# Kernel tuning notes

Measured on AMD Instinct MI355X. Metric: run time of the kernel, lower is better.

## Reference

```python
import jax, jax.numpy as jnp
from jax import lax
import numpy as np

D_MODEL = 1024
BATCH = 4
SEQ = 8192
DEPTH = 2

HGRN_HEADS = 4
HGRN_DK = D_MODEL // (2 * HGRN_HEADS)
HGRN_DV = D_MODEL // (2 * HGRN_HEADS)
RET_HEADS = 4
RET_DK = D_MODEL // (2 * RET_HEADS)
RET_DV = D_MODEL // (2 * RET_HEADS)
LIN_CHUNK = 64
EVEN_COLS = [HGRN_HEADS * HGRN_DK, HGRN_HEADS * HGRN_DK, HGRN_HEADS * HGRN_DV, HGRN_HEADS * HGRN_DV,
             RET_HEADS * RET_DK, RET_HEADS * RET_DK, RET_HEADS * RET_DV, RET_HEADS * RET_DV]
EVEN_MIX_OUT = HGRN_HEADS * HGRN_DV + RET_HEADS * RET_DV

NSA_HD = 64
NSA_HEADS = D_MODEL // NSA_HD
NSA_KV_GROUPS = 2
CMP_BLOCK = 32
CMP_STRIDE = 16
SLC_BLOCK = 64
SLC_TOPN = 16
WINDOW = 512
Q_BLOCK = 128
KVW = NSA_KV_GROUPS * NSA_HD
ODD_COLS = [NSA_HEADS * NSA_HD, KVW, KVW, KVW, KVW, KVW, KVW, 3 * NSA_HEADS]

FFN_HIDDEN = ((8 * D_MODEL // 3 + 255) // 256) * 256
N_EVEN = (DEPTH + 1) // 2
N_ODD = DEPTH // 2
RMS_EPS = 1e-6
NEG_INF = -1e30
FORCE_SCORE = 1e9


def rmsnorm(x, g):
    xf = x.astype(jnp.float32)
    y = xf * lax.rsqrt(jnp.mean(xf * xf, axis=-1, keepdims=True) + RMS_EPS)
    return (y * g.astype(jnp.float32)).astype(x.dtype)


def split_cols(a, sizes):
    return jnp.split(a, np.cumsum(sizes)[:-1].tolist(), axis=-1)


def to_chunks(a, c):
    b, t, h, d = a.shape
    return a.reshape(b, t // c, c, h, d).transpose(1, 0, 3, 2, 4)


def from_chunks(a):
    n, b, h, c, d = a.shape
    return a.transpose(1, 0, 3, 2, 4).reshape(b, n * c, h, d)


def hgrn2_chunked(q, k, v, log_f):
    b_, t_, h_, dk = q.shape
    dv = v.shape[-1]
    c = LIN_CHUNK
    causal = jnp.tril(jnp.ones((c, c), dtype=bool))[:, :, None]

    def step(state, inp):
        qi, ki, vi, gi = inp
        cum = jnp.cumsum(gi, axis=2)
        diff = cum[:, :, :, None, :] - cum[:, :, None, :, :]
        decay = jnp.exp(jnp.where(causal, diff, NEG_INF))
        attn = jnp.einsum('bhid,bhjd,bhijd->bhij', qi, ki, decay)
        out = jnp.einsum('bhij,bhjv->bhiv', attn, vi) + jnp.einsum('bhid,bhdv->bhiv', qi * jnp.exp(cum), state)
        last = cum[:, :, -1:, :]
        state = jnp.exp(last[:, :, 0, :])[..., None] * state + jnp.einsum('bhjd,bhjv->bhdv', ki * jnp.exp(last - cum), vi)
        return state, out

    s0 = jnp.zeros((b_, h_, dk, dv), jnp.float32)
    xs = tuple(to_chunks(a.astype(jnp.float32), c) for a in (q, k, v, log_f))
    _, o = lax.scan(step, s0, xs)
    return from_chunks(o)


def retention_chunked(q, k, v, log_gamma):
    b_, t_, h_, dk = q.shape
    dv = v.shape[-1]
    c = LIN_CHUNK
    pos = jnp.arange(c, dtype=jnp.float32)
    rel = pos[:, None] - pos[None, :]
    decay = jnp.where(rel[None] >= 0, jnp.exp(jnp.maximum(rel, 0.0)[None] * log_gamma[:, None, None]), 0.0)
    q_decay = jnp.exp((pos + 1.0)[None, :] * log_gamma[:, None])[..., None]
    k_decay = jnp.exp((c - 1.0 - pos)[None, :] * log_gamma[:, None])[..., None]
    chunk_decay = jnp.exp(c * log_gamma)[:, None, None]

    def step(state, inp):
        qi, ki, vi = inp
        attn = jnp.einsum('bhid,bhjd->bhij', qi, ki) * decay
        out = jnp.einsum('bhij,bhjv->bhiv', attn, vi) + jnp.einsum('bhid,bhdv->bhiv', qi * q_decay, state)
        state = chunk_decay * state + jnp.einsum('bhjd,bhjv->bhdv', ki * k_decay, vi)
        return state, out

    s0 = jnp.zeros((b_, h_, dk, dv), jnp.float32)
    xs = tuple(to_chunks(a.astype(jnp.float32), c) for a in (q, k, v))
    _, o = lax.scan(step, s0, xs)
    return from_chunks(o)


def even_mixer(h, w_in, lower_bound, hgrn_norm, ret_norm, w_out):
    b_, t_, _ = h.shape
    hq, hf, hi, hg, rq, rk, rv, rg = split_cols(h @ w_in, EVEN_COLS)
    heads = lambda a, n: a.reshape(b_, t_, n, -1)
    f = lower_bound + (1.0 - lower_bound) * jax.nn.sigmoid(hf.astype(jnp.float32))
    o_h = hgrn2_chunked(heads(jax.nn.silu(hq), HGRN_HEADS), heads(1.0 - f, HGRN_HEADS),
                        heads(hi, HGRN_HEADS), heads(jnp.log(f), HGRN_HEADS))
    o_h = rmsnorm(o_h, hgrn_norm) * jax.nn.silu(heads(hg, HGRN_HEADS).astype(jnp.float32))
    log_gamma = jnp.log(1.0 - jnp.exp2(-5.0 - jnp.arange(RET_HEADS, dtype=jnp.float32)))
    o_r = retention_chunked(heads(rq, RET_HEADS), heads(rk, RET_HEADS) * (RET_DK ** -0.5),
                            heads(rv, RET_HEADS), log_gamma)
    o_r = rmsnorm(o_r, ret_norm) * jax.nn.silu(heads(rg, RET_HEADS).astype(jnp.float32))
    o = jnp.concatenate([o_h.reshape(b_, t_, -1), o_r.reshape(b_, t_, -1)], axis=-1)
    return o.astype(h.dtype) @ w_out


def alibi_slopes(n):
    return jnp.exp2(-8.0 * jnp.arange(1, n + 1, dtype=jnp.float32) / n)


def compress_blocks(k, pos_emb, w1, w2):
    b_, t_, g_, d = k.shape
    r = CMP_BLOCK // CMP_STRIDE
    ch = k.reshape(b_, t_ // CMP_STRIDE, CMP_STRIDE, g_, d)
    nc = t_ // CMP_STRIDE - r + 1
    blocks = jnp.concatenate([ch[:, j:j + nc] for j in range(r)], axis=2)
    blocks = blocks + pos_emb[None, None, :, None, :]
    flat = blocks.transpose(0, 1, 3, 2, 4).reshape(b_, nc, g_, CMP_BLOCK * d)
    return jax.nn.silu(flat @ w1) @ w2


def cmp_to_slc_overlap(nc, ns):
    c0 = jnp.arange(nc) * CMP_STRIDE
    s0 = jnp.arange(ns) * SLC_BLOCK
    lo = jnp.maximum(c0[:, None], s0[None, :])
    hi = jnp.minimum(c0[:, None] + CMP_BLOCK, s0[None, :] + SLC_BLOCK)
    return (jnp.maximum(hi - lo, 0) / CMP_BLOCK).astype(jnp.float32)


def odd_mixer(h, w_in, cmp_pos_k, cmp_pos_v, cmp_w1_k, cmp_w2_k, cmp_w1_v, cmp_w2_v, w_out):
    b_, t_, _ = h.shape
    H, G, d = NSA_HEADS, NSA_KV_GROUPS, NSA_HD
    R = H // G
    q, kc, vc, ks, vs, kw, vw, gl = split_cols(h @ w_in, ODD_COLS)
    q = q.reshape(b_, t_, H, d) * (d ** -0.5)
    kvh = lambda a: a.reshape(b_, t_, G, d)
    k_cmp = compress_blocks(kvh(kc), cmp_pos_k, cmp_w1_k, cmp_w2_k)
    v_cmp = compress_blocks(kvh(vc), cmp_pos_v, cmp_w1_v, cmp_w2_v)
    nc = k_cmp.shape[1]
    ns = t_ // SLC_BLOCK
    n_sel = min(SLC_TOPN, ns)
    overlap = cmp_to_slc_overlap(nc, ns)
    c_end = jnp.arange(nc) * CMP_STRIDE + CMP_BLOCK - 1
    k_sb = kvh(ks).reshape(b_, ns, SLC_BLOCK, G, d).transpose(0, 3, 1, 2, 4)
    v_sb = kvh(vs).reshape(b_, ns, SLC_BLOCK, G, d).transpose(0, 3, 1, 2, 4)
    kw_pad = jnp.pad(kvh(kw), ((0, 0), (WINDOW, 0), (0, 0), (0, 0)))
    vw_pad = jnp.pad(kvh(vw), ((0, 0), (WINDOW, 0), (0, 0), (0, 0)))
    slopes = alibi_slopes(H).reshape(G, R)
    gates = jax.nn.sigmoid(gl.astype(jnp.float32)).reshape(b_, t_, H, 3)
    gather = jax.vmap(jax.vmap(lambda tbl, ix: tbl[ix]))
    nq = t_ // Q_BLOCK
    f32 = jnp.float32

    def block(args):
        n, qb, gb = args
        qg = qb.reshape(b_, Q_BLOCK, G, R, d)
        t = n * Q_BLOCK + jnp.arange(Q_BLOCK)
        s_c = jnp.einsum('bqgrd,bcgd->bgrqc', qg, k_cmp, preferred_element_type=f32)
        dist_c = (t[:, None] - c_end[None, :]).astype(f32)
        valid_c = dist_c >= 0
        s_c = jnp.where(valid_c, s_c - slopes[None, :, :, None, None] * dist_c, NEG_INF)
        p_c = jax.nn.softmax(s_c, axis=-1) * valid_c
        o_c = jnp.einsum('bgrqc,bcgd->bqgrd', p_c, v_cmp.astype(f32))
        p_slc = jnp.einsum('bgrqc,cj->bgqj', p_c, overlap)
        qblk = t // SLC_BLOCK
        js = jnp.arange(ns)
        forced = (js[None, :] == 0) | (js[None, :] == qblk[:, None]) | (js[None, :] == qblk[:, None] - 1)
        allowed = js[None, :] <= qblk[:, None]
        score = jnp.where(forced, FORCE_SCORE, jnp.where(allowed, p_slc, NEG_INF))
        _, idx = lax.top_k(score, n_sel)
        kg = gather(k_sb, idx)
        vg = gather(v_sb, idx)
        s_s = jnp.einsum('bqgrd,bgqnld->bgrqnl', qg, kg, preferred_element_type=f32)
        spos = idx[..., None] * SLC_BLOCK + jnp.arange(SLC_BLOCK)
        dist_s = (t[None, None, :, None, None] - spos).astype(f32)[:, :, None]
        s_s = jnp.where(dist_s >= 0, s_s - slopes[None, :, :, None, None, None] * dist_s, NEG_INF)
        p_s = jax.nn.softmax(s_s.reshape(b_, G, R, Q_BLOCK, -1), axis=-1).reshape(s_s.shape)
        o_s = jnp.einsum('bgrqnl,bgqnld->bqgrd', p_s, vg.astype(f32))
        kwb = lax.dynamic_slice_in_dim(kw_pad, n * Q_BLOCK, WINDOW + Q_BLOCK, axis=1)
        vwb = lax.dynamic_slice_in_dim(vw_pad, n * Q_BLOCK, WINDOW + Q_BLOCK, axis=1)
        wpos = n * Q_BLOCK - WINDOW + jnp.arange(WINDOW + Q_BLOCK)
        dist_w = t[:, None] - wpos[None, :]
        valid_w = (dist_w >= 0) & (dist_w < WINDOW) & (wpos[None, :] >= 0)
        s_w = jnp.einsum('bqgrd,bkgd->bgrqk', qg, kwb, preferred_element_type=f32)
        s_w = jnp.where(valid_w, s_w - slopes[None, :, :, None, None] * dist_w.astype(f32), NEG_INF)
        p_w = jax.nn.softmax(s_w, axis=-1)
        o_w = jnp.einsum('bgrqk,bkgd->bqgrd', p_w, vwb.astype(f32))
        g5 = gb.reshape(b_, Q_BLOCK, G, R, 3)
        o = g5[..., 0:1] * o_c + g5[..., 1:2] * o_s + g5[..., 2:3] * o_w
        return o.reshape(b_, Q_BLOCK, H * d)

    qblocks = q.reshape(b_, nq, Q_BLOCK, H, d).transpose(1, 0, 2, 3, 4)
    gblocks = gates.reshape(b_, nq, Q_BLOCK, H, 3).transpose(1, 0, 2, 3, 4)
    out = lax.map(block, (jnp.arange(nq), qblocks, gblocks))
    out = out.transpose(1, 0, 2, 3).reshape(b_, t_, H * d)
    return out.astype(h.dtype) @ w_out


def swiglu(h, w_gate_up, w_down):
    g, u = jnp.split(h @ w_gate_up, 2, axis=-1)
    return (jax.nn.silu(g) * u) @ w_down


def setup_inputs(seed: int = 0) -> dict:
    key = jax.random.key(seed)
    ks = jax.random.split(key, 20)
    f32 = jnp.float32
    w = lambda k, shape, fan_in: jax.random.normal(k, shape, f32) * (fan_in ** -0.5)
    gain = lambda k, shape: 1.0 + 0.02 * jax.random.normal(k, shape, f32)
    even_in = sum(EVEN_COLS)
    odd_in = sum(ODD_COLS)
    return {
        'x': jax.random.normal(ks[0], (BATCH, SEQ, D_MODEL), f32),
        'mix_norm': gain(ks[1], (DEPTH, D_MODEL)),
        'ffn_norm': gain(ks[2], (DEPTH, D_MODEL)),
        'final_norm': gain(ks[3], (D_MODEL,)),
        'even_w_in': w(ks[4], (N_EVEN, D_MODEL, even_in), D_MODEL),
        'hgrn_lower_bounds': 0.1 * jax.random.normal(ks[5], (N_EVEN + 1, HGRN_HEADS * HGRN_DK), f32),
# ... rest of the reference not shown
```

## Files before the change

kernel.hip:

```cpp
#include <hip/hip_runtime.h>
#include <hip/hip_cooperative_groups.h>
#include <cstdio>
#include <cstdint>
namespace cg = cooperative_groups;
namespace pg8 {
#define PG8_LAS __attribute__((address_space(3)))
typedef unsigned short bf16_t;
typedef short bf16x8 __attribute__((ext_vector_type(8)));
typedef float f32x4 __attribute__((ext_vector_type(4)));
typedef unsigned u32x4 __attribute__((ext_vector_type(4)));
constexpr int BM = 256, BK = 64, HALF = 128, HTB = HALF * BK * 2  , STAGE_BYTES = 8 * HTB, NXCD = 8, WGM = 8;

__host__ __device__ __forceinline__ int lds_byte(int r, int c) { const int st = (r >> 4) * 2 + (c >> 5), rr = r & 15, cc = c & 31, ob = rr * 64 + cc * 2; return st * 1024 + (ob ^ (((ob >> 9) & 1) << 5)); }
__host__ __device__ __forceinline__ void stage_rc(int b, int& R, int& C) { const int st = b / 1024, sb = b % 1024, swz = sb ^ (((sb >> 9) & 1) << 5); R = (st >> 1) * 16 + swz / 64; C = (st & 1) * 32 + (swz % 64) / 2; }
__host__ __device__ __forceinline__ int perm32(int rho) { const int n = rho >> 4, i = rho & 15; return 8 * (i >> 2) + 4 * n + (i & 3); }

struct Unit { int pm, pn; };
struct Gemm { const bf16_t* A; const bf16_t* Bt; int M, N, K; };

struct StaticOrder {
    int nM, nN, nwg, G, c;
    __host__ __device__ void init(int M, int N, int G_, int c_) { nM = M / BM; nN = N / BM; nwg = nM * nN; G = G_; c = c_; }
    __host__ __device__ bool next(int i, Unit& u) const {
        const long L = (long)i * G + c; if (L >= nwg) return false;
// ... 167 lines not shown
DI float siluf_(float x) { return x * __builtin_amdgcn_rcpf(1.0f + __expf(-x)); }

DI float rowscale(const float* rs, int row, int fq) {
    const f32x4 p = *(const f32x4*)(rs + (size_t)row * 16 + 4 * fq);
    float s = (p.x + p.y) + (p.z + p.w); s += __shfl_xor(s, 16); s += __shfl_xor(s, 32);
    return rsqrtf(s * (1.f / D) + RMS_EPS);
}
struct EpiStore {
    static constexpr bool PERM = true, AFTER_DRAIN = false;
    bf16* O; int ldc; const float* rs;
    DI void operator()(const pg8::f32x4 (&acc)[2][2][4][2], const pg8::Unit& u, int wr, int wc, int fr, int fq) const {
        const int row0 = u.pm * 256 + wr * 64 + fr, col0 = u.pn * 256 + wc * 32 + 8 * fq;
#pragma unroll
        for (int ai = 0; ai < 2; ++ai)
#pragma unroll
            for (int m = 0; m < 4; ++m) { const int row = row0 + ai * 128 + m * 16; bf16* rowp = O + (size_t)row * ldc + col0;
                const float r = rs ? rowscale(rs, row, fq) : 1.f;
#pragma unroll
                for (int bj = 0; bj < 2; ++bj) { const pg8::f32x4 v0 = acc[ai][bj][m][0] * r, v1 = acc[ai][bj][m][1] * r;
                    u32x4 w; w.x = pk2(v0[0], v0[1]); w.y = pk2(v0[2], v0[3]); w.z = pk2(v1[0], v1[1]); w.w = pk2(v1[2], v1[3]);
                    *(u32x4*)(rowp + bj * 128) = w; } }
    }
};
struct EpiSwiglu {
    static constexpr bool PERM = true, AFTER_DRAIN = false;
    bf16* O; const float* rs;
    DI void operator()(const pg8::f32x4 (&acc)[2][2][4][2], const pg8::Unit& u, int wr, int wc, int fr, int fq) const {
        const int row0 = u.pm * 256 + wr * 64 + fr, col0 = u.pn * 128 + wc * 32 + 8 * fq;
#pragma unroll
        for (int ai = 0; ai < 2; ++ai)
#pragma unroll
            for (int m = 0; m < 4; ++m) { const int row = row0 + ai * 128 + m * 16; bf16* rowp = O + (size_t)row * FF + col0;
                const float rsc = rowscale(rs, row, fq);
                float r[8];
#pragma unroll
                for (int n = 0; n < 2; ++n)
#pragma unroll
                    for (int e = 0; e < 4; ++e) { const float g = acc[ai][0][m][n][e] * rsc, up = acc[ai][1][m][n][e] * rsc; r[n * 4 + e] = g * __builtin_amdgcn_rcpf(1.0f + __expf(-g)) * up; }
                u32x4 w; w.x = pk2(r[0], r[1]); w.y = pk2(r[2], r[3]); w.z = pk2(r[4], r[5]); w.w = pk2(r[6], r[7]);
                *(u32x4*)rowp = w; }
    }
};
struct EpiResid {
    static constexpr bool PERM = false, AFTER_DRAIN = false;
    const float* base; float* out; bf16* hb; float* rs;
    DI void operator()(const pg8::f32x4 (&acc)[2][2][4][2], const pg8::Unit& u, int wr, int wc, int fr, int fq) const {
// ... 108 lines not shown
            __builtin_amdgcn_fence(__ATOMIC_RELEASE, "agent");
            asm volatile("s_waitcnt vmcnt(0)" ::: "memory");
            const unsigned og = xb_add(&bar[XB_TOP], 1u);
            const unsigned tg = og / nx;
            if (og + 1u == (tg + 1u) * nx) xb_add(&bar[XB_TOPGEN], 1u);
            else XB_SPIN(xb_ld(&bar[XB_TOPGEN]) == tg, bar);
            __builtin_amdgcn_fence(__ATOMIC_ACQUIRE, "agent");
            xb_add(&bar[XB_XGEN(b.x)], 1u);
            asm volatile("s_waitcnt vmcnt(0)" ::: "memory");
        } else {
            XB_SPIN(xb_ld(&bar[XB_XGEN(b.x)]) == gen, bar);
            __builtin_amdgcn_fence(__ATOMIC_ACQUIRE, "agent");
            asm volatile("s_waitcnt vmcnt(0)" ::: "memory");
        }
    }
    __syncthreads();
}
constexpr int LA_UNITS = NB * 8 * 128;
constexpr int KT_LD = 72, QT_LD = 136;
#define LA_BAR() do { asm volatile("s_waitcnt lgkmcnt(0)" ::: "memory"); __builtin_amdgcn_s_barrier(); asm volatile("" ::: "memory"); } while (0)
struct LaRaw { unsigned f[16], qv[16], v[16]; float lba, lbb; };
template <bool WANT_Q>
DI void la_issue(const bf16* Y0, const float* lbraw, int unit, int d, int rg, LaRaw& R) {
    const int b = unit >> 10, hh = (unit >> 7) & 7, n = unit & 127;
    const bf16* Yb = Y0 + (size_t)(b * T + n * 64 + 16 * rg) * EIN + d;
    const int cf = hh < 4 ? 512 + hh * 128 : 2560 + (hh - 4) * 128;
    const int cq = hh < 4 ? hh * 128 : 2048 + (hh - 4) * 128;
    const int cv = hh < 4 ? 1024 + hh * 128 : 3072 + (hh - 4) * 128;
#pragma unroll
    for (int e = 0; e < 16; ++e) { R.f[e] = Yb[(size_t)e * EIN + cf]; if (WANT_Q) R.qv[e] = Yb[(size_t)e * EIN + cq]; R.v[e] = Yb[(size_t)e * EIN + cv]; }
    const int li = (hh & 3) * 128 + d; R.lba = lbraw[li]; R.lbb = lbraw[512 + li];
    asm volatile("" ::: "memory");
}
template <bool WANT_Q>
DI void la_math(const LaRaw& R, int hh, float (&lg)[16], float (&kk)[16], float (&qq)[16]) {
    if (hh < 4) {
        const float mx = fmaxf(R.lba, R.lbb), ea = __expf(R.lba - mx), eb = __expf(R.lbb - mx), lbv = ea / (ea + eb);
#pragma unroll
        for (int e = 0; e < 16; ++e) { const float x = bf2f((bf16)R.f[e]); const float f = lbv + (1.f - lbv) * sigmoidf_(x); lg[e] = __logf(f); kk[e] = 1.f - f;
            if (WANT_Q) qq[e] = siluf_(bf2f((bf16)R.qv[e])); }
    } else {
        const int r = hh - 4; const float lgam = __logf(1.f - exp2f(-5.f - (float)r));
#pragma unroll
        for (int e = 0; e < 16; ++e) { lg[e] = lgam; kk[e] = bf2f((bf16)R.f[e]) * 0.08838834764831845f; if (WANT_Q) qq[e] = bf2f((bf16)R.qv[e]); }
    }
    float run = 0.f;
#pragma unroll
    for (int e = 0; e < 16; ++e) { run += lg[e]; lg[e] = run; }
}
DI void la_store_vt(const LaRaw& R, int d, int rg, LAS bf16* VT) {
    LAS u32x4* dst = (LAS u32x4*)(VT + d * KT_LD + 16 * rg);
    dst[0] = (u32x4){R.v[0] | (R.v[1] << 16), R.v[2] | (R.v[3] << 16), R.v[4] | (R.v[5] << 16), R.v[6] | (R.v[7] << 16)};
    dst[1] = (u32x4){R.v[8] | (R.v[9] << 16), R.v[10] | (R.v[11] << 16), R.v[12] | (R.v[13] << 16), R.v[14] | (R.v[15] << 16)};
}
DI void la_state_phase(const bf16* Y0, const float* lbraw, bf16* ST, float* DEC, LAS unsigned char* lds) {
    LAS bf16* KT = (LAS bf16*)lds; LAS bf16* VT = KT + 128 * KT_LD; LAS float* tot = (LAS float*)(VT + 128 * KT_LD);
    const int tid = threadIdx.x, lane = tid & 63, w = tid >> 6, l15 = lane & 15, q = lane >> 4, d = tid & 127, rg = tid >> 7;
    LaRaw R;
    if ((int)blockIdx.x < LA_UNITS) la_issue<false>(Y0, lbraw, blockIdx.x, d, rg, R);
    for (int unit = blockIdx.x; unit < LA_UNITS; unit += gridDim.x) {
        const int hh = (unit >> 7) & 7;
        float lg[16], kk[16], qq[16];
        la_math<false>(R, hh, lg, kk, qq);
        tot[rg * 128 + d] = lg[15];
        la_store_vt(R, d, rg, VT);
        { const int nx = unit + (int)gridDim.x; la_issue<false>(Y0, lbraw, nx < LA_UNITS ? nx : unit, d, rg, R); }
        LA_BAR();
        float pre = 0.f, last = 0.f;
#pragma unroll
        for (int g2 = 0; g2 < 4; ++g2) { const float tv = tot[g2 * 128 + d]; if (g2 < rg) pre += tv; last += tv; }
        unsigned wv[8];
#pragma unroll
        for (int e = 0; e < 8; ++e) { const float c0 = pre + lg[2 * e], c1 = pre + lg[2 * e + 1]; wv[e] = pk2(kk[2 * e] * __expf(last - c0), kk[2 * e + 1] * __expf(last - c1)); }
        LAS u32x4* dst = (LAS u32x4*)(KT + d * KT_LD + 16 * rg);
        dst[0] = (u32x4){wv[0], wv[1], wv[2], wv[3]}; dst[1] = (u32x4){wv[4], wv[5], wv[6], wv[7]};
        if (rg == 0) DEC[(size_t)unit * 128 + d] = __expf(last);
        LA_BAR();
        f32x4 acc[8];
#pragma unroll
        for (int dt = 0; dt < 8; ++dt) acc[dt] = (f32x4){0.f, 0.f, 0.f, 0.f};
#pragma unroll
        for (int ks = 0; ks < 2; ++ks) { const bf16x8 bv = *(const LAS bf16x8*)(VT + (16 * w + l15) * KT_LD + 32 * ks + 8 * q);
#pragma unroll
            for (int dt = 0; dt < 8; ++dt) { const bf16x8 ak = *(const LAS bf16x8*)(KT + (16 * dt + l15) * KT_LD + 32 * ks + 8 * q); acc[dt] = MFMA16(ak, bv, acc[dt]); } }
        bf16* so = ST + (size_t)unit * 16384 + (16 * w + l15) * 128 + 4 * q;
#pragma unroll
        for (int dt = 0; dt < 8; ++dt) { u32x2 o; o.x = pk2(acc[dt][0], acc[dt][1]); o.y = pk2(acc[dt][2], acc[dt][3]); *(u32x2*)(so + 16 * dt) = o; }
        LA_BAR();
    }
}
DI void la_scan_phase(bf16* ST, const float* DEC) {
    const int gid = blockIdx.x * 512 + threadIdx.x, nth = gridDim.x * 512;
    for (int wk = gid; wk < 32 * 4096; wk += nth) {
        const int bh = wk >> 12, e4 = (wk & 4095) * 4, d = e4 & 127;
        f32x4 s = {0.f, 0.f, 0.f, 0.f};
        bf16* sp = ST + (size_t)bh * 128 * 16384 + e4; const float* dp = DEC + (size_t)bh * 128 * 128 + d;
        for (int n0 = 0; n0 < 128; n0 += 8) {
            u32x2 uv[8]; f32x4 dv[8];
#pragma unroll
            for (int i = 0; i < 8; ++i) { uv[i] = *(const u32x2*)(sp + (size_t)(n0 + i) * 16384); dv[i] = *(const f32x4*)(dp + (size_t)(n0 + i) * 128); }
#pragma unroll
            for (int i = 0; i < 8; ++i) { u32x2 o; o.x = pk2(s.x, s.y); o.y = pk2(s.z, s.w); *(u32x2*)(sp + (size_t)(n0 + i) * 16384) = o;
                s.x = dv[i].x * s.x + bflo(uv[i].x); s.y = dv[i].y * s.y + bfhi(uv[i].x); s.z = dv[i].z * s.z + bflo(uv[i].y); s.w = dv[i].w * s.w + bfhi(uv[i].y); }
        }
    }
}
DI void la_out_phase(const bf16* Y0, const float* lbraw, const bf16* ST, const float* gh, const float* gr, bf16* MIX, LAS unsigned char* lds) {
    LAS bf16* QT = (LAS bf16*)lds; LAS bf16* K2 = QT + 64 * QT_LD; LAS bf16* QS = K2 + 64 * QT_LD; LAS bf16* VT = QS + 64 * QT_LD;
    LAS float* tot = (LAS float*)(VT + 128 * KT_LD); LAS float* ssq = tot + 512; LAS float* gnl = ssq + 128;
    const int tid = threadIdx.x, lane = tid & 63, w = tid >> 6, l15 = lane & 15, q = lane >> 4, d = tid & 127, rg = tid >> 7;
    const int it = w & 3, vh = w >> 2;
    if (tid < 256) gnl[tid] = tid < 128 ? gh[tid] : gr[tid - 128];
    __syncthreads();
    const int irow = 16 * it + l15;
    LaRaw R;
    if ((int)blockIdx.x < LA_UNITS) la_issue<true>(Y0, lbraw, blockIdx.x, d, rg, R);
    for (int unit = blockIdx.x; unit < LA_UNITS; unit += gridDim.x) {
        const int b = unit >> 10, hh = (unit >> 7) & 7, n = unit & 127;
        const int row0 = b * T + n * 64;
        const bf16* gp = Y0 + (size_t)(row0 + irow) * EIN + (hh < 4 ? 1536 + hh * 128 : 3584 + (hh - 4) * 128) + 64 * vh + 4 * q;
        u32x2 gw[4];
#pragma unroll
        for (int vt = 0; vt < 4; ++vt) gw[vt] = *(const u32x2*)(gp + 16 * vt);
        const bf16* sb = ST + (size_t)unit * 16384;
        bf16x8 sfr[4][4];
#pragma unroll
        for (int ks = 0; ks < 4; ++ks)
#pragma unroll
            for (int vt = 0; vt < 4; ++vt) sfr[ks][vt] = *(const bf16x8*)(sb + (64 * vh + 16 * vt + l15) * 128 + 32 * ks + 8 * q);
        asm volatile("" ::: "memory");
        float lg[16], kk[16], qq[16];
        la_math<true>(R, hh, lg, kk, qq);
        tot[rg * 128 + d] = lg[15];
        la_store_vt(R, d, rg, VT);
        { const int nx = unit + (int)gridDim.x; la_issue<true>(Y0, lbraw, nx < LA_UNITS ? nx : unit, d, rg, R); }
        LA_BAR();
        float pre = 0.f;
#pragma unroll
        for (int g2 = 0; g2 < 4; ++g2) { const float tv = tot[g2 * 128 + d]; if (g2 < rg) pre += tv; }
        const float ref = tot[d] + tot[128 + d];
#pragma unroll
        for (int e = 0; e < 16; ++e) { const float c = pre + lg[e]; const int j = 16 * rg + e;
            QT[j * QT_LD + d] = f2bf(qq[e] * __expf(c - ref)); K2[j * QT_LD + d] = f2bf(kk[e] * __expf(ref - c)); QS[j * QT_LD + d] = f2bf(qq[e] * __expf(c)); }
        LA_BAR();
        f32x4 at[4];
#pragma unroll
        for (int jt = 0; jt < 4; ++jt) at[jt] = (f32x4){0.f, 0.f, 0.f, 0.f};
#pragma unroll
        for (int ks = 0; ks < 4; ++ks) { const bf16x8 bq = *(const LAS bf16x8*)(QT + (16 * it + l15) * QT_LD + 32 * ks + 8 * q);
#pragma unroll
            for (int jt = 0; jt < 4; ++jt) { const bf16x8 ak = *(const LAS bf16x8*)(K2 + (16 * jt + l15) * QT_LD + 32 * ks + 8 * q); at[jt] = MFMA16(ak, bq, at[jt]); } }
#pragma unroll
        for (int jt = 0; jt < 4; ++jt)
#pragma unroll
            for (int r = 0; r < 4; ++r) { const int j = 16 * jt + 4 * q + r; if (j > irow) at[jt][r] = 0.f; }
        f32x4 o[4];
#pragma unroll
        for (int vt = 0; vt < 4; ++vt) o[vt] = (f32x4){0.f, 0.f, 0.f, 0.f};
#pragma unroll
        for (int k2 = 0; k2 < 2; ++k2) {
            u32x4 pw; pw.x = pk2(at[2 * k2][0], at[2 * k2][1]); pw.y = pk2(at[2 * k2][2], at[2 * k2][3]); pw.z = pk2(at[2 * k2 + 1][0], at[2 * k2 + 1][1]); pw.w = pk2(at[2 * k2 + 1][2], at[2 * k2 + 1][3]);
            const bf16x8 pf = __builtin_bit_cast(bf16x8, pw);
#pragma unroll
            for (int vt = 0; vt < 4; ++vt) { const LAS bf16* vp = VT + (64 * vh + 16 * vt + l15) * KT_LD + 32 * k2 + 4 * q;
                const u32x2 lo = *(const LAS u32x2*)vp, hi = *(const LAS u32x2*)(vp + 16);
                const bf16x8 av = __builtin_bit_cast(bf16x8, ((u32x4){lo.x, lo.y, hi.x, hi.y})); o[vt] = MFMA16(av, pf, o[vt]); }
        }
#pragma unroll
        for (int ks = 0; ks < 4; ++ks) { const bf16x8 bq = *(const LAS bf16x8*)(QS + (16 * it + l15) * QT_LD + 32 * ks + 8 * q);
#pragma unroll
            for (int vt = 0; vt < 4; ++vt) o[vt] = MFMA16(sfr[ks][vt], bq, o[vt]); }
        float ss = 0.f;
#pragma unroll
        for (int vt = 0; vt < 4; ++vt) ss += (o[vt][0] * o[vt][0] + o[vt][1] * o[vt][1]) + (o[vt][2] * o[vt][2] + o[vt][3] * o[vt][3]);
        ss += __shfl_xor(ss, 16); ss += __shfl_xor(ss, 32);
        if (q == 0) ssq[vh * 64 + irow] = ss;
        LA_BAR();
        const float rs = rsqrtf((ssq[irow] + ssq[64 + irow]) * (1.f / 128.f) + RMS_EPS);
        const LAS float* gn = gnl + (hh < 4 ? 0 : 128);
        bf16* op = MIX + (size_t)(row0 + irow) * D + hh * 128;
#pragma unroll
        for (int vt = 0; vt < 4; ++vt) { const int v0 = 64 * vh + 16 * vt + 4 * q; const f32x4 gv = *(const LAS f32x4*)(gn + v0);
            u32x2 ow; ow.x = pk2(o[vt][0] * rs * gv.x * siluf_(bflo(gw[vt].x)), o[vt][1] * rs * gv.y * siluf_(bfhi(gw[vt].x)));
            ow.y = pk2(o[vt][2] * rs * gv.z * siluf_(bflo(gw[vt].y)), o[vt][3] * rs * gv.w * siluf_(bfhi(gw[vt].y))); *(u32x2*)(op + v0) = ow; }
        LA_BAR();
    }
}
constexpr int NC = 511, NCP = 512;
DI void nsa_compress_phase(const bf16* Y1, const float* posk, const float* posv, const bf16* w1kT, const bf16* w1vT, const bf16* w2kT, const bf16* w2vT,
                           bf16* KCMP, bf16* VCMPT, LAS unsigned char* lds, int gw, int ngw, int lane) {
    const int l15 = lane & 15, q = lane >> 4, wv = (threadIdx.x >> 6), grp = wv >> 2, nt = wv & 3;
    LAS bf16* h1s = (LAS bf16*)lds + grp * 16 * 72;
    for (int base = 0; base < 512; base += ngw / 4) {
        int task = base + (gw >> 2); const bool tvalid = task < 512; if (!tvalid) task = 511;
        const int kv = task & 1, rt = task >> 1;
        int r = rt * 16 + l15; const bool rvalid = tvalid && (r < NB * NC * 2); if (r >= NB * NC * 2) r = NB * NC * 2 - 1;
        const int b = r / (NC * 2), rem = r % (NC * 2), i = rem >> 1, g = rem & 1;
        const bf16* src = Y1 + (size_t)(b * T + 16 * i) * OINP + (kv ? 1152 : 1024) + g * 64;
        const float* pos = kv ? posv : posk; const bf16* w1 = (kv ? w1vT : w1kT) + (size_t)(16 * nt + l15) * 2048; const bf16* w2 = kv ? w2vT : w2kT;
        f32x4 acc = {0.f, 0.f, 0.f, 0.f};
#pragma unroll 8
        for (int ks = 0; ks < 64; ++ks) {
            const int p = ks >> 1, d0 = (ks & 1) * 32 + 8 * q;
            const u32x4 xv = *(const u32x4*)(src + (size_t)p * OINP + d0);
            const f32x4 p0 = *(const f32x4*)(pos + p * 64 + d0), p1 = *(const f32x4*)(pos + p * 64 + d0 + 4);
            u32x4 bw; bw.x = pk2(bflo(xv.x) + p0.x, bfhi(xv.x) + p0.y); bw.y = pk2(bflo(xv.y) + p0.z, bfhi(xv.y) + p0.w);
            bw.z = pk2(bflo(xv.z) + p1.x, bfhi(xv.z) + p1.y); bw.w = pk2(bflo(xv.w) + p1.z, bfhi(xv.w) + p1.w);
            const bf16x8 af = *(const bf16x8*)(w1 + 32 * ks + 8 * q);
            acc = MFMA16(af, __builtin_bit_cast(bf16x8, bw), acc);
// ... 138 lines not shown
                    int s = 0;
                    for (; s + 1 < nst; s += 2) {
                        CMP_FETCH(s + 2, kr2, vr2) CMP_COMPUTE(s, KBUF(0), VBUF(0)) tile_store(KBUF(1), VBUF(1), tid, kr, vr); LDS_BAR();
                        CMP_FETCH(s + 3, kr, vr) CMP_COMPUTE(s + 1, KBUF(1), VBUF(1)) tile_store(KBUF(0), VBUF(0), tid, kr2, vr2); LDS_BAR();
                    }
                    if (s < nst) { CMP_COMPUTE(s, KBUF(0), VBUF(0)) LDS_BAR(); }
                }
#undef CMP_FETCH
#undef CMP_COMPUTE
                float l = lp; l += __shfl_xor(l, 16); l += __shfl_xor(l, 32); inv = l > 0.f ? 1.0f / l : 0.f;
                if (q == 0) { invl[w * 16 + l15] = inv; myslab[l15 * SLAB_LD + 16 * nst] = carry; }
            }
            const float gi = g0 * inv;
#pragma unroll
            for (int dt = 0; dt < 4; ++dt) { ot[dt][0] = gi * acc[dt][0]; ot[dt][1] = gi * acc[dt][1]; ot[dt][2] = gi * acc[dt][2]; ot[dt][3] = gi * acc[dt][3]; }
        }
        LDS_BAR();
#ifndef SELN_REP
#define SELN_REP 1
#endif
        unsigned u0 = 0, u1 = 0, u2 = 0, u3 = 0, am0 = 0, am1 = 0, am2 = 0, am3 = 0;
#pragma unroll 1
        for (int rep3_ = 0; rep3_ < SELN_REP; ++rep3_) {
#pragma unroll 1
        for (int tt = 0; tt < 2; ++tt) {
            const int tok = 2 * w + tt;
            float s0 = 0.f, s1 = 0.f;
#pragma unroll
            for (int ww = 0; ww < 8; ++ww) { const float il = invl[ww * 16 + tok]; s0 += slab[(ww * 16 + tok) * SLAB_LD + lane] * il; s1 += slab[(ww * 16 + tok) * SLAB_LD + lane + 64] * il; }
            const int j0 = lane, j1 = lane + 64;
            const bool v0 = j0 <= qblk, v1 = j1 <= qblk;
            const bool f0 = (j0 == 0) || (j0 == qblk) || (j0 == qblk - 1), f1 = (j1 == qblk) || (j1 == qblk - 1);
            const unsigned k0 = f0 ? 0x7f000000u : __float_as_uint(s0), k1 = f1 ? 0x7f000000u : __float_as_uint(s1);
            unsigned Tk = 0u;
#pragma unroll 1
            for (int bit = 30; bit >= 0; --bit) { const unsigned trial = Tk | (1u << bit);
                const int c = __popcll(__ballot(v0 && k0 >= trial)) + __popcll(__ballot(v1 && k1 >= trial)); if (c >= 16) Tk = trial; }
            const bool gt0 = v0 && k0 > Tk, gt1 = v1 && k1 > Tk, eq0 = v0 && k0 == Tk, eq1 = v1 && k1 == Tk;
            const unsigned long long mq0 = __ballot(eq0), mq1 = __ballot(eq1);
            const int need = 16 - (__popcll(__ballot(gt0)) + __popcll(__ballot(gt1)));
            const unsigned long long lt = (1ull << lane) - 1ull;
            const int r0 = __popcll(mq0 & lt), r1 = __popcll(mq0) + __popcll(mq1 & lt);
            const unsigned long long m0 = __ballot(gt0 || (eq0 && r0 < need)), m1 = __ballot(gt1 || (eq1 && r1 < need));
            if (lane == 0) { selm[tok * 4 + 0] = (unsigned)m0; selm[tok * 4 + 1] = (unsigned)(m0 >> 32); selm[tok * 4 + 2] = (unsigned)m1; selm[tok * 4 + 3] = (unsigned)(m1 >> 32); }
        }
        LDS_BAR();
        unsigned om = selm[lane], am = om;
        om |= __shfl_xor(om, 4); om |= __shfl_xor(om, 8); om |= __shfl_xor(om, 16); om |= __shfl_xor(om, 32);
        am &= __shfl_xor(am, 4); am &= __shfl_xor(am, 8); am &= __shfl_xor(am, 16); am &= __shfl_xor(am, 32);
        u0 = __builtin_amdgcn_readlane(om, 0); u1 = __builtin_amdgcn_readlane(om, 1); u2 = __builtin_amdgcn_readlane(om, 2); u3 = __builtin_amdgcn_readlane(om, 3);
        am0 = __builtin_amdgcn_readlane(am, 0); am1 = __builtin_amdgcn_readlane(am, 1); am2 = __builtin_amdgcn_readlane(am, 2); am3 = __builtin_amdgcn_readlane(am, 3);
        if (tid < 128) { const int wd = tid >> 5, bt = tid & 31;
            const unsigned uw = wd == 0 ? u0 : wd == 1 ? u1 : wd == 2 ? u2 : u3;
            if ((uw >> bt) & 1u) { const int pos = (wd > 0 ? __popc(u0) : 0) + (wd > 1 ? __popc(u1) : 0) + (wd > 2 ? __popc(u2) : 0) + __popc(uw & ((1u << bt) - 1u)); blist[pos] = (unsigned)tid; } }
        if (SELN_REP > 1) LDS_BAR();
        }
        const int nsel = __popc(u0) + __popc(u1) + __popc(u2) + __popc(u3);
        LDS_BAR();
#ifndef SEL_REP
#define SEL_REP 1
#endif
#pragma unroll 1
        for (int rep2_ = 0; rep2_ < SEL_REP; ++rep2_) {
            const bf16* kb = Y1 + (size_t)b * T * OINP + 1280 + g * 64; const bf16* vt = VST + (size_t)(b * 2 + g) * 64 * T;
            float lp = 0.f; f32x4 acc[4];
#pragma unroll
            for (int dt = 0; dt < 4; ++dt) acc[dt] = (f32x4){0.f, 0.f, 0.f, 0.f};
// ... 82 lines not shown
#define WSP(off) ((bf16*)(a.ws + (off)))
#define W_EIN WSP(WS_EIN)
#define W_EOUT WSP(WS_EOUT)
#define W_OIN WSP(WS_OIN)
#define W_OOUT WSP(WS_OOUT)
#define W_GU WSP(WS_GU)
#define W_DN WSP(WS_DN)
#define W1K WSP(WS_W1K)
#define W1V WSP(WS_W1V)
#define W2K WSP(WS_W2K)
#define W2V WSP(WS_W2V)
#define DEC ((float*)(a.ws + WS_DEC))
#define KCMP WSP(WS_KCMP)
#define VCMPT WSP(WS_VCMPT)
#define Y WSP(WS_Y)
#define VST WSP(WS_VST)
#define VWT WSP(WS_VWT)
#define HN WSP(WS_HN)
#define ST WSP(WS_ST)
#define RS ((float*)(a.ws + WS_RS))
#define HB WSP(WS_HB)
    const int lo = a.ph_lo, hi = a.ph_hi;
#define PH(k) if (lo <= (k) && (k) < hi)
#define SEAM(k) if (lo <= (k) && (k) + 1 < hi && hi > 0) { if ((k) == 0) grid.sync(); else xcd_barrier(xbar); }
    PH(0) {
        LAS float* scr = (LAS float*)(lds + wave * 8448);
        constexpr int I0 = 2048, I1 = 512, I2 = 1024, I3 = 512, I4 = 2816, I5 = 1408, I6 = 64, I7 = 2;
        constexpr int NIT = I0 + I1 + I2 + I3 + 2 * I4 + 2 * I5 + 2 * I6 + 2 * I7;
        for (int it = gw; it < NIT; it += ngw) {
            int r = it;
            if (r < I0) { transpose_item(a.in[4], 1024, EIN, EIN, W_EIN, 0, scr, r, lane); continue; } r -= I0;
            if (r < I1) { transpose_item(a.in[8], 1024, 1024, 1024, W_EOUT, 0, scr, r, lane); continue; } r -= I1;
            if (r < I2) { transpose_item(a.in[9], 1024, OIN, OINP, W_OIN, 0, scr, r, lane, a.in[1] + D); continue; } r -= I2;
            if (r < I3) { transpose_item(a.in[16], 1024, 1024, 1024, W_OOUT, 0, scr, r, lane); continue; } r -= I3;
            if (r < 2 * I4) { const int l = r / I4; transpose_item(a.in[17] + (size_t)l * D * 2 * FF, 1024, 2 * FF, 2 * FF, W_GU + (size_t)l * GU_STRIDE, 1, scr, r % I4, lane, a.in[2] + l * D); continue; } r -= 2 * I4;
            if (r < 2 * I5) { const int l = r / I5; transpose_item(a.in[18] + (size_t)l * FF * D, FF, 1024, 1024, W_DN + (size_t)l * DN_STRIDE, 0, scr, r % I5, lane); continue; } r -= 2 * I5;
            if (r < I6) { transpose_item(a.in[12], 2048, 64, 64, W1K, 0, scr, r, lane); continue; } r -= I6;
            if (r < I6) { transpose_item(a.in[14], 2048, 64, 64, W1V, 0, scr, r, lane); continue; } r -= I6;
            if (r < I7) { transpose_item(a.in[13], 64, 64, 64, W2K, 0, scr, r, lane); continue; } r -= I7;
            transpose_item(a.in[15], 64, 64, 64, W2V, 0, scr, r, lane);
        }
        norm_rows_bf16(a.in[0], a.in[1], HN, gw, ngw, lane);
    }
    SEAM(0);
    PH(1) { EpiStore E{Y, EIN, nullptr}; run_gemm(lds, HN, W_EIN, EIN, 1024, E); }
    SEAM(1);
    PH(2) { la_state_phase(Y, a.in[5], ST, DEC, lds); }
    SEAM(2);
    PH(3) { la_scan_phase(ST, DEC); }
    SEAM(3);
    PH(4) { la_out_phase(Y, a.in[5], ST, a.in[6], a.in[7], HN, lds); }
    SEAM(4);
    PH(5) { EpiResid E{a.in[0], a.out, HB, RS}; run_gemm(lds, HN, W_EOUT, 1024, 1024, E); }
    SEAM(5);
    PH(7) { EpiSwiglu E{Y, RS}; run_gemm(lds, HB, W_GU, 2 * FF, 1024, E); }
    SEAM(7);
    PH(8) { EpiResid E{a.out, a.out, HB, RS + 16 * M}; run_gemm(lds, Y, W_DN, 1024, FF, E); }
    SEAM(8);
    PH(10) { EpiStore E{Y, OINP, RS + 16 * M}; run_gemm(lds, HB, W_OIN, OINP, 1024, E); }
    SEAM(10);
    PH(11) { nsa_compress_phase(Y, a.in[10], a.in[11], W1K, W1V, W2K, W2V, KCMP, VCMPT, lds, gw, ngw, lane); nsa_vt_phase(Y, VST, VWT, gw, ngw, lane); }
    SEAM(11);
    PH(12) { nsa_attn_phase(Y, KCMP, VCMPT, VST, VWT, HN, lds); }
    SEAM(12);
    PH(13) { EpiResid E{a.out, a.out, HB, RS + 32 * M}; run_gemm(lds, HN, W_OOUT, 1024, 1024, E); }
    SEAM(13);
    PH(15) { EpiSwiglu E{Y, RS + 32 * M}; run_gemm(lds, HB, W_GU + GU_STRIDE, 2 * FF, 1024, E); }
    SEAM(15);
// ... 32 lines not shown
```

Baseline: 2.887 ms.

## Chunk-major projection layout, multiplicative decay, prefetched state tiles, paired top-k selection

The input projection epilogue now writes Y in a chunk-major per-head layout, so the linear-attention phases read contiguous tiles instead of strided rows. Decay is carried as products of gates rather than log-cumsum plus exp, which removes many exp and log calls at some risk of underflow over long products. The output phase prefetches the next unit's state and gate tiles into LDS registers to overlap with compute. NSA top-k selection processes two tokens per wave at once to share ballot loops. The seam barrier also changes so every seam uses the XCD barrier instead of a grid sync at seam 0.

```diff
diff --git a/kernel.hip b/kernel.hip
--- a/kernel.hip
+++ b/kernel.hip
@@ -213,6 +213,22 @@
                     *(u32x4*)(rowp + bj * 128) = w; } }
     }
 };
+struct EpiStoreLA {
+    static constexpr bool PERM = true, AFTER_DRAIN = false;
+    bf16* O;
+    DI void operator()(const pg8::f32x4 (&acc)[2][2][4][2], const pg8::Unit& u, int wr, int wc, int fr, int fq) const {
+        const int row0 = u.pm * 256 + wr * 64 + fr, col0 = u.pn * 256 + wc * 32 + 8 * fq;
+#pragma unroll
+        for (int ai = 0; ai < 2; ++ai)
+#pragma unroll
+            for (int m = 0; m < 4; ++m) { const int row = row0 + ai * 128 + m * 16; const int bb = row >> 13, n = (row >> 6) & 127, r = row & 63;
+#pragma unroll
+                for (int bj = 0; bj < 2; ++bj) { const int col = col0 + bj * 128; const int arr = (col >> 9) & 3, hh = ((col >> 11) << 2) | ((col >> 7) & 3), c = col & 127;
+                    const pg8::f32x4 v0 = acc[ai][bj][m][0], v1 = acc[ai][bj][m][1];
+                    u32x4 w; w.x = pk2(v0[0], v0[1]); w.y = pk2(v0[2], v0[3]); w.z = pk2(v1[0], v1[1]); w.w = pk2(v1[2], v1[3]);
+                    *(u32x4*)(O + ((size_t)((((bb * 8 + hh) * 128 + n) * 4 + arr)) << 13) + r * 128 + c) = w; } }
+    }
+};
 struct EpiSwiglu {
     static constexpr bool PERM = true, AFTER_DRAIN = false;
     bf16* O; const float* rs;
@@ -367,31 +383,25 @@
 struct LaRaw { unsigned f[16], qv[16], v[16]; float lba, lbb; };
 template <bool WANT_Q>
 DI void la_issue(const bf16* Y0, const float* lbraw, int unit, int d, int rg, LaRaw& R) {
-    const int b = unit >> 10, hh = (unit >> 7) & 7, n = unit & 127;
-    const bf16* Yb = Y0 + (size_t)(b * T + n * 64 + 16 * rg) * EIN + d;
-    const int cf = hh < 4 ? 512 + hh * 128 : 2560 + (hh - 4) * 128;
-    const int cq = hh < 4 ? hh * 128 : 2048 + (hh - 4) * 128;
-    const int cv = hh < 4 ? 1024 + hh * 128 : 3072 + (hh - 4) * 128;
-#pragma unroll
-    for (int e = 0; e < 16; ++e) { R.f[e] = Yb[(size_t)e * EIN + cf]; if (WANT_Q) R.qv[e] = Yb[(size_t)e * EIN + cq]; R.v[e] = Yb[(size_t)e * EIN + cv]; }
+    const int hh = (unit >> 7) & 7;
+    const bf16* Yb = Y0 + ((size_t)unit << 15) + (16 * rg) * 128 + d;
+#pragma unroll
+    for (int e = 0; e < 16; ++e) { R.f[e] = Yb[8192 + e * 128]; if (WANT_Q) R.qv[e] = Yb[e * 128]; R.v[e] = Yb[16384 + e * 128]; }
     const int li = (hh & 3) * 128 + d; R.lba = lbraw[li]; R.lbb = lbraw[512 + li];
     asm volatile("" ::: "memory");
 }
 template <bool WANT_Q>
-DI void la_math(const LaRaw& R, int hh, float (&lg)[16], float (&kk)[16], float (&qq)[16]) {
+DI void la_math(const LaRaw& R, int hh, float (&fd)[16], float (&kk)[16], float (&qq)[16]) {
     if (hh < 4) {
         const float mx = fmaxf(R.lba, R.lbb), ea = __expf(R.lba - mx), eb = __expf(R.lbb - mx), lbv = ea / (ea + eb);
 #pragma unroll
-        for (int e = 0; e < 16; ++e) { const float x = bf2f((bf16)R.f[e]); const float f = lbv + (1.f - lbv) * sigmoidf_(x); lg[e] = __logf(f); kk[e] = 1.f - f;
+        for (int e = 0; e < 16; ++e) { const float x = bf2f((bf16)R.f[e]); const float f = lbv + (1.f - lbv) * sigmoidf_(x); fd[e] = f; kk[e] = 1.f - f;
             if (WANT_Q) qq[e] = siluf_(bf2f((bf16)R.qv[e])); }
     } else {
-        const int r = hh - 4; const float lgam = __logf(1.f - exp2f(-5.f - (float)r));
-#pragma unroll
-        for (int e = 0; e < 16; ++e) { lg[e] = lgam; kk[e] = bf2f((bf16)R.f[e]) * 0.08838834764831845f; if (WANT_Q) qq[e] = bf2f((bf16)R.qv[e]); }
-    }
-    float run = 0.f;
-#pragma unroll
-    for (int e = 0; e < 16; ++e) { run += lg[e]; lg[e] = run; }
+        const int r = hh - 4; const float gam = 1.f - exp2f(-5.f - (float)r);
+#pragma unroll
+        for (int e = 0; e < 16; ++e) { fd[e] = gam; kk[e] = bf2f((bf16)R.f[e]) * 0.08838834764831845f; if (WANT_Q) qq[e] = bf2f((bf16)R.qv[e]); }
+    }
 }
 DI void la_store_vt(const LaRaw& R, int d, int rg, LAS bf16* VT) {
     LAS u32x4* dst = (LAS u32x4*)(VT + d * KT_LD + 16 * rg);
@@ -405,21 +415,24 @@
     if ((int)blockIdx.x < LA_UNITS) la_issue<false>(Y0, lbraw, blockIdx.x, d, rg, R);
     for (int unit = blockIdx.x; unit < LA_UNITS; unit += gridDim.x) {
         const int hh = (unit >> 7) & 7;
-        float lg[16], kk[16], qq[16];
-        la_math<false>(R, hh, lg, kk, qq);
-        tot[rg * 128 + d] = lg[15];
+        float fd[16], kk[16], qq[16];
+        LaRaw R2; { const int nx = unit + (int)gridDim.x; la_issue<false>(Y0, lbraw, nx < LA_UNITS ? nx : unit, d, rg, R2); }
+        la_math<false>(R, hh, fd, kk, qq);
+        float run = 1.f;
+#pragma unroll
+        for (int e = 15; e >= 0; --e) { kk[e] *= run; run *= fd[e]; }
+        tot[rg * 128 + d] = run;
         la_store_vt(R, d, rg, VT);
-        { const int nx = unit + (int)gridDim.x; la_issue<false>(Y0, lbraw, nx < LA_UNITS ? nx : unit, d, rg, R); }
         LA_BAR();
-        float pre = 0.f, last = 0.f;
-#pragma unroll
-        for (int g2 = 0; g2 < 4; ++g2) { const float tv = tot[g2 * 128 + d]; if (g2 < rg) pre += tv; last += tv; }
+        float post = 1.f, last = 1.f;
+#pragma unroll
+        for (int g2 = 0; g2 < 4; ++g2) { const float tv = tot[g2 * 128 + d]; if (g2 > rg) post *= tv; last *= tv; }
         unsigned wv[8];
 #pragma unroll
-        for (int e = 0; e < 8; ++e) { const float c0 = pre + lg[2 * e], c1 = pre + lg[2 * e + 1]; wv[e] = pk2(kk[2 * e] * __expf(last - c0), kk[2 * e + 1] * __expf(last - c1)); }
+        for (int e = 0; e < 8; ++e) wv[e] = pk2(kk[2 * e] * post, kk[2 * e + 1] * post);
         LAS u32x4* dst = (LAS u32x4*)(KT + d * KT_LD + 16 * rg);
         dst[0] = (u32x4){wv[0], wv[1], wv[2], wv[3]}; dst[1] = (u32x4){wv[4], wv[5], wv[6], wv[7]};
-        if (rg == 0) DEC[(size_t)unit * 128 + d] = __expf(last);
+        if (rg == 0) DEC[(size_t)unit * 128 + d] = last;
         LA_BAR();
         f32x4 acc[8];
 #pragma unroll
@@ -431,6 +444,7 @@
         bf16* so = ST + (size_t)unit * 16384 + (16 * w + l15) * 128 + 4 * q;
 #pragma unroll
         for (int dt = 0; dt < 8; ++dt) { u32x2 o; o.x = pk2(acc[dt][0], acc[dt][1]); o.y = pk2(acc[dt][2], acc[dt][3]); *(u32x2*)(so + 16 * dt) = o; }
+        R = R2;
         LA_BAR();
     }
 }
@@ -453,6 +467,8 @@
 DI void la_out_phase(const bf16* Y0, const float* lbraw, const bf16* ST, const float* gh, const float* gr, bf16* MIX, LAS unsigned char* lds) {
     LAS bf16* QT = (LAS bf16*)lds; LAS bf16* K2 = QT + 64 * QT_LD; LAS bf16* QS = K2 + 64 * QT_LD; LAS bf16* VT = QS + 64 * QT_LD;
     LAS float* tot = (LAS float*)(VT + 128 * KT_LD); LAS float* ssq = tot + 512; LAS float* gnl = ssq + 128;
+    LAS bf16* SB = (LAS bf16*)(gnl + 256);
+    LAS bf16* GB = SB + 128 * QT_LD;
     const int tid = threadIdx.x, lane = tid & 63, w = tid >> 6, l15 = lane & 15, q = lane >> 4, d = tid & 127, rg = tid >> 7;
     const int it = w & 3, vh = w >> 2;
     if (tid < 256) gnl[tid] = tid < 128 ? gh[tid] : gr[tid - 128];
@@ -460,34 +476,46 @@
     const int irow = 16 * it + l15;
     LaRaw R;
     if ((int)blockIdx.x < LA_UNITS) la_issue<true>(Y0, lbraw, blockIdx.x, d, rg, R);
+    u32x4 s2[4], g2r[2];
+#define LA_FETCH_SG(un) { const bf16* sp_ = ST + ((size_t)(un) << 14); const bf16* gq_ = Y0 + ((size_t)(un) << 15) + 24576; \
+        _Pragma("unroll") for (int c_ = 0; c_ < 4; ++c_) s2[c_] = *(const u32x4*)(sp_ + (size_t)(tid + 512 * c_) * 8); \
+        _Pragma("unroll") for (int c_ = 0; c_ < 2; ++c_) g2r[c_] = *(const u32x4*)(gq_ + (size_t)(tid + 512 * c_) * 8); asm volatile("" ::: "memory"); }
+#define LA_STORE_SG() { \
+        _Pragma("unroll") for (int c_ = 0; c_ < 4; ++c_) { const int ch_ = tid + 512 * c_; *(LAS u32x4*)(SB + (ch_ >> 4) * QT_LD + (ch_ & 15) * 8) = s2[c_]; } \
+        _Pragma("unroll") for (int c_ = 0; c_ < 2; ++c_) { const int ch_ = tid + 512 * c_; *(LAS u32x4*)(GB + (ch_ >> 4) * QT_LD + (ch_ & 15) * 8) = g2r[c_]; } }
+    LA_FETCH_SG(blockIdx.x)
+    LA_STORE_SG()
     for (int unit = blockIdx.x; unit < LA_UNITS; unit += gridDim.x) {
         const int b = unit >> 10, hh = (unit >> 7) & 7, n = unit & 127;
         const int row0 = b * T + n * 64;
-        const bf16* gp = Y0 + (size_t)(row0 + irow) * EIN + (hh < 4 ? 1536 + hh * 128 : 3584 + (hh - 4) * 128) + 64 * vh + 4 * q;
-        u32x2 gw[4];
-#pragma unroll
-        for (int vt = 0; vt < 4; ++vt) gw[vt] = *(const u32x2*)(gp + 16 * vt);
-        const bf16* sb = ST + (size_t)unit * 16384;
-        bf16x8 sfr[4][4];
-#pragma unroll
-        for (int ks = 0; ks < 4; ++ks)
-#pragma unroll
-            for (int vt = 0; vt < 4; ++vt) sfr[ks][vt] = *(const bf16x8*)(sb + (64 * vh + 16 * vt + l15) * 128 + 32 * ks + 8 * q);
-        asm volatile("" ::: "memory");
-        float lg[16], kk[16], qq[16];
-        la_math<true>(R, hh, lg, kk, qq);
-        tot[rg * 128 + d] = lg[15];
+        float fd[16], kk[16], qq[16];
+        LaRaw R2; { const int nx = unit + (int)gridDim.x, un = nx < LA_UNITS ? nx : unit; la_issue<true>(Y0, lbraw, un, d, rg, R2); LA_FETCH_SG(un) }
+#ifndef A3_REP
+#define A3_REP 1
+#endif
+#pragma unroll 1
+        for (int rep5_ = 0; rep5_ < A3_REP; ++rep5_) {
+        la_math<true>(R, hh, fd, kk, qq);
+        float run = 1.f;
+#pragma unroll
+        for (int e = 0; e < 16; ++e) { run *= fd[e]; fd[e] = run; }
+        tot[rg * 128 + d] = run;
         la_store_vt(R, d, rg, VT);
-        { const int nx = unit + (int)gridDim.x; la_issue<true>(Y0, lbraw, nx < LA_UNITS ? nx : unit, d, rg, R); }
         LA_BAR();
-        float pre = 0.f;
-#pragma unroll
-        for (int g2 = 0; g2 < 4; ++g2) { const float tv = tot[g2 * 128 + d]; if (g2 < rg) pre += tv; }
-        const float ref = tot[d] + tot[128 + d];
-#pragma unroll
-        for (int e = 0; e < 16; ++e) { const float c = pre + lg[e]; const int j = 16 * rg + e;
-            QT[j * QT_LD + d] = f2bf(qq[e] * __expf(c - ref)); K2[j * QT_LD + d] = f2bf(kk[e] * __expf(ref - c)); QS[j * QT_LD + d] = f2bf(qq[e] * __expf(c)); }
+        float pre = 1.f;
+#pragma unroll
+        for (int g2 = 0; g2 < 4; ++g2) { const float tv = tot[g2 * 128 + d]; if (g2 < rg) pre *= tv; }
+        const float ref = tot[d] * tot[128 + d], iref = __builtin_amdgcn_rcpf(ref);
+#pragma unroll
+        for (int e = 0; e < 16; ++e) { const float P = pre * fd[e], qP = qq[e] * P; const int j = 16 * rg + e;
+            QT[j * QT_LD + d] = f2bf(qP * iref); K2[j * QT_LD + d] = f2bf(kk[e] * ref * __builtin_amdgcn_rcpf(P)); QS[j * QT_LD + d] = f2bf(qP); }
         LA_BAR();
+        }
+#ifndef A3B_REP
+#define A3B_REP 1
+#endif
+#pragma unroll 1
+        for (int rep6_ = 0; rep6_ < A3B_REP; ++rep6_) {
         f32x4 at[4];
 #pragma unroll
         for (int jt = 0; jt < 4; ++jt) at[jt] = (f32x4){0.f, 0.f, 0.f, 0.f};
@@ -514,7 +542,7 @@
 #pragma unroll
         for (int ks = 0; ks < 4; ++ks) { const bf16x8 bq = *(const LAS bf16x8*)(QS + (16 * it + l15) * QT_LD + 32 * ks + 8 * q);
 #pragma unroll
-            for (int vt = 0; vt < 4; ++vt) o[vt] = MFMA16(sfr[ks][vt], bq, o[vt]); }
+            for (int vt = 0; vt < 4; ++vt) { const bf16x8 as = *(const LAS bf16x8*)(SB + (64 * vh + 16 * vt + l15) * QT_LD + 32 * ks + 8 * q); o[vt] = MFMA16(as, bq, o[vt]); } }
         float ss = 0.f;
 #pragma unroll
         for (int vt = 0; vt < 4; ++vt) ss += (o[vt][0] * o[vt][0] + o[vt][1] * o[vt][1]) + (o[vt][2] * o[vt][2] + o[vt][3] * o[vt][3]);
@@ -525,11 +553,18 @@
         const LAS float* gn = gnl + (hh < 4 ? 0 : 128);
         bf16* op = MIX + (size_t)(row0 + irow) * D + hh * 128;
 #pragma unroll
-        for (int vt = 0; vt < 4; ++vt) { const int v0 = 64 * vh + 16 * vt + 4 * q; const f32x4 gv = *(const LAS f32x4*)(gn + v0);
-            u32x2 ow; ow.x = pk2(o[vt][0] * rs * gv.x * siluf_(bflo(gw[vt].x)), o[vt][1] * rs * gv.y * siluf_(bfhi(gw[vt].x)));
-            ow.y = pk2(o[vt][2] * rs * gv.z * siluf_(bflo(gw[vt].y)), o[vt][3] * rs * gv.w * siluf_(bfhi(gw[vt].y))); *(u32x2*)(op + v0) = ow; }
+        for (int vt = 0; vt < 4; ++vt) { const int v0 = 64 * vh + 16 * vt + 4 * q; const f32x4 gv = *(const LAS f32x4*)(gn + v0); const u32x2 gw = *(const LAS u32x2*)(GB + irow * QT_LD + v0);
+            u32x2 ow; ow.x = pk2(o[vt][0] * rs * gv.x * siluf_(bflo(gw.x)), o[vt][1] * rs * gv.y * siluf_(bfhi(gw.x)));
+            ow.y = pk2(o[vt][2] * rs * gv.z * siluf_(bflo(gw.y)), o[vt][3] * rs * gv.w * siluf_(bfhi(gw.y))); *(u32x2*)(op + v0) = ow; }
+        if (A3B_REP > 1) LA_BAR();
+        }
         LA_BAR();
-    }
+        LA_STORE_SG()
+        R = R2;
+        LA_BAR();
+    }
+#undef LA_FETCH_SG
+#undef LA_STORE_SG
 }
 constexpr int NC = 511, NCP = 512;
 DI void nsa_compress_phase(const bf16* Y1, const float* posk, const float* posv, const bf16* w1kT, const bf16* w1vT, const bf16* w2kT, const bf16* w2vT,
@@ -714,27 +749,35 @@
         unsigned u0 = 0, u1 = 0, u2 = 0, u3 = 0, am0 = 0, am1 = 0, am2 = 0, am3 = 0;
 #pragma unroll 1
         for (int rep3_ = 0; rep3_ < SELN_REP; ++rep3_) {
-#pragma unroll 1
-        for (int tt = 0; tt < 2; ++tt) {
-            const int tok = 2 * w + tt;
-            float s0 = 0.f, s1 = 0.f;
-#pragma unroll
-            for (int ww = 0; ww < 8; ++ww) { const float il = invl[ww * 16 + tok]; s0 += slab[(ww * 16 + tok) * SLAB_LD + lane] * il; s1 += slab[(ww * 16 + tok) * SLAB_LD + lane + 64] * il; }
+        {
+            const int tokA = 2 * w, tokB = 2 * w + 1;
+            float sA0 = 0.f, sA1 = 0.f, sB0 = 0.f, sB1 = 0.f;
+#pragma unroll
+            for (int ww = 0; ww < 8; ++ww) { const float ilA = invl[ww * 16 + tokA], ilB = invl[ww * 16 + tokB];
+                sA0 += slab[(ww * 16 + tokA) * SLAB_LD + lane] * ilA; sA1 += slab[(ww * 16 + tokA) * SLAB_LD + lane + 64] * ilA;
+                sB0 += slab[(ww * 16 + tokB) * SLAB_LD + lane] * ilB; sB1 += slab[(ww * 16 + tokB) * SLAB_LD + lane + 64] * ilB; }
             const int j0 = lane, j1 = lane + 64;
             const bool v0 = j0 <= qblk, v1 = j1 <= qblk;
             const bool f0 = (j0 == 0) || (j0 == qblk) || (j0 == qblk - 1), f1 = (j1 == qblk) || (j1 == qblk - 1);
-            const unsigned k0 = f0 ? 0x7f000000u : __float_as_uint(s0), k1 = f1 ? 0x7f000000u : __float_as_uint(s1);
-            unsigned Tk = 0u;
+            const unsigned kA0 = f0 ? 0x7f000000u : __float_as_uint(sA0), kA1 = f1 ? 0x7f000000u : __float_as_uint(sA1);
+            const unsigned kB0 = f0 ? 0x7f000000u : __float_as_uint(sB0), kB1 = f1 ? 0x7f000000u : __float_as_uint(sB1);
+            unsigned TA = 0u, TB = 0u;
 #pragma unroll 1
-            for (int bit = 30; bit >= 0; --bit) { const unsigned trial = Tk | (1u << bit);
-                const int c = __popcll(__ballot(v0 && k0 >= trial)) + __popcll(__ballot(v1 && k1 >= trial)); if (c >= 16) Tk = trial; }
-            const bool gt0 = v0 && k0 > Tk, gt1 = v1 && k1 > Tk, eq0 = v0 && k0 == Tk, eq1 = v1 && k1 == Tk;
-            const unsigned long long mq0 = __ballot(eq0), mq1 = __ballot(eq1);
-            const int need = 16 - (__popcll(__ballot(gt0)) + __popcll(__ballot(gt1)));
+            for (int bit = 30; bit >= 0; --bit) { const unsigned trA = TA | (1u << bit), trB = TB | (1u << bit);
+                const int cA = __popcll(__ballot(v0 && kA0 >= trA)) + __popcll(__ballot(v1 && kA1 >= trA));
+                const int cB = __popcll(__ballot(v0 && kB0 >= trB)) + __popcll(__ballot(v1 && kB1 >= trB));
+                if (cA >= 16) TA = trA; if (cB >= 16) TB = trB; }
             const unsigned long long lt = (1ull << lane) - 1ull;
-            const int r0 = __popcll(mq0 & lt), r1 = __popcll(mq0) + __popcll(mq1 & lt);
-            const unsigned long long m0 = __ballot(gt0 || (eq0 && r0 < need)), m1 = __ballot(gt1 || (eq1 && r1 < need));
-            if (lane == 0) { selm[tok * 4 + 0] = (unsigned)m0; selm[tok * 4 + 1] = (unsigned)(m0 >> 32); selm[tok * 4 + 2] = (unsigned)m1; selm[tok * 4 + 3] = (unsigned)(m1 >> 32); }
+#define SEL_FINISH(tok, k0, k1, Tk) { \
+                const bool gt0 = v0 && k0 > Tk, gt1 = v1 && k1 > Tk, eq0 = v0 && k0 == Tk, eq1 = v1 && k1 == Tk; \
+                const unsigned long long mq0 = __ballot(eq0), mq1 = __ballot(eq1); \
+                const int need = 16 - (__popcll(__ballot(gt0)) + __popcll(__ballot(gt1))); \
+                const int r0 = __popcll(mq0 & lt), r1 = __popcll(mq0) + __popcll(mq1 & lt);        \
+                const unsigned long long m0 = __ballot(gt0 || (eq0 && r0 < need)), m1 = __ballot(gt1 || (eq1 && r1 < need)); \
+                if (lane == 0) { selm[(tok) * 4 + 0] = (unsigned)m0; selm[(tok) * 4 + 1] = (unsigned)(m0 >> 32); selm[(tok) * 4 + 2] = (unsigned)m1; selm[(tok) * 4 + 3] = (unsigned)(m1 >> 32); } }
+            SEL_FINISH(tokA, kA0, kA1, TA)
+            SEL_FINISH(tokB, kB0, kB1, TB)
+#undef SEL_FINISH
         }
         LDS_BAR();
         unsigned om = selm[lane], am = om;
@@ -863,7 +906,7 @@
 #define HB WSP(WS_HB)
     const int lo = a.ph_lo, hi = a.ph_hi;
 #define PH(k) if (lo <= (k) && (k) < hi)
-#define SEAM(k) if (lo <= (k) && (k) + 1 < hi && hi > 0) { if ((k) == 0) grid.sync(); else xcd_barrier(xbar); }
+#define SEAM(k) if (lo <= (k) && (k) + 1 < hi && hi > 0) { if (a.ph_lo < 0) grid.sync();   xcd_barrier(xbar); }
     PH(0) {
         LAS float* scr = (LAS float*)(lds + wave * 8448);
         constexpr int I0 = 2048, I1 = 512, I2 = 1024, I3 = 512, I4 = 2816, I5 = 1408, I6 = 64, I7 = 2;
@@ -884,7 +927,7 @@
         norm_rows_bf16(a.in[0], a.in[1], HN, gw, ngw, lane);
     }
     SEAM(0);
-    PH(1) { EpiStore E{Y, EIN, nullptr}; run_gemm(lds, HN, W_EIN, EIN, 1024, E); }
+    PH(1) { EpiStoreLA E{Y}; run_gemm(lds, HN, W_EIN, EIN, 1024, E); }
     SEAM(1);
     PH(2) { la_state_phase(Y, a.in[5], ST, DEC, lds); }
     SEAM(2);
```

Measured after the change: 2.827 ms. 1.02x faster.
